# Performance work log

Measured on AMD Instinct MI355X. Metric: run time of the kernel, lower is better.

## Reference

```python
"""Hybrid chunk-streaming encoder trunk: one inference step serving two request groups.

Layer i (i = 0..DEPTH-1) applies, with pre-RMSNorm and plain residual adds:
  even i: mixer A, chunk-band multi-head attention (own chunk + 8 previous chunks of
          64 frames) with a learned per-head bias indexed by clipped relative distance;
  odd i:  mixer B, chunk-rounded sliding-window grouped-query attention (own chunk + 2
          previous chunks, covering a 128-frame window) with ALiBi slopes and learned
          per-head attention sinks;
  then a dense squared-ReLU MLP (hidden 4*D_MODEL). A final RMSNorm closes the trunk.

Inputs:
  x_prompt  (BATCH, SEQ, D_MODEL)          first frames of new streams, positions 0..SEQ-1
  x_sample  (DEC_BATCH, DEC_SEQ, D_MODEL)  next frames of running streams, positions PAST_LEN..
  cache_a_k, cache_a_v (N_A, DEC_BATCH, min(512, PAST_LEN), A_HEADS, A_HEAD_DIM)
  cache_b_k, cache_b_v (N_B, DEC_BATCH, min(128, PAST_LEN), B_KV_HEADS, B_HEAD_DIM)
  N_A = number of mixer-A layers, N_B = number of mixer-B layers.

Output tuple:
  (y_prompt (BATCH, SEQ, D_MODEL),
   y_sample (DEC_BATCH, DEC_SEQ, D_MODEL),
   state_a_k_prompt, state_a_v_prompt  (N_A, BATCH, min(512, SEQ), A_HEADS, A_HEAD_DIM),
   state_b_k_prompt, state_b_v_prompt  (N_B, BATCH, min(128, SEQ), B_KV_HEADS, B_HEAD_DIM),
   state_a_k_sample, state_a_v_sample  (N_A, DEC_BATCH, min(512, PAST_LEN), A_HEADS, A_HEAD_DIM),
   state_b_k_sample, state_b_v_sample  (N_B, DEC_BATCH, min(128, PAST_LEN), B_KV_HEADS, B_HEAD_DIM))
The sample states are the rolled buffers: the newest rows of [cache ; new rows].
"""
import functools
import jax, jax.numpy as jnp
from jax import lax
import numpy as np

D_MODEL = 2048
BATCH = 4
SEQ = 8192
DEPTH = 4
DEC_BATCH = 8
DEC_SEQ = 16
PAST_LEN = 1024

CHUNK = 64
N_MIXERS = 2
A_HEADS = 16
A_HEAD_DIM = D_MODEL // A_HEADS
A_PREV_CHUNKS = 8
A_REL_CLIP = 128
B_WINDOW = 128
B_PREV_CHUNKS = B_WINDOW // CHUNK
B_HEAD_DIM = 64
B_Q_HEADS = D_MODEL // B_HEAD_DIM
B_KV_HEADS = 8
B_GROUP = B_Q_HEADS // B_KV_HEADS
D_FF = 4 * D_MODEL
RMS_EPS = 1e-6
NEG_INF = -1e30


def _n_layers_of(kind):
    return len([i for i in range(DEPTH) if i % N_MIXERS == kind])


def _rmsnorm(x, g):
    x32 = x.astype(jnp.float32)
    y = x32 * lax.rsqrt(jnp.mean(x32 * x32, axis=-1, keepdims=True) + RMS_EPS)
    return (y * g.astype(jnp.float32)).astype(x.dtype)


def _sq_relu_mlp(h, w_up, w_down):
    return jnp.square(jax.nn.relu(h @ w_up)) @ w_down


def _relpos_bias(table, rel):
    idx = jnp.clip(rel, -A_REL_CLIP, A_REL_CLIP) + A_REL_CLIP
    return table.astype(jnp.float32)[:, idx][:, None]


def _alibi_bias(rel):
    slopes = jnp.asarray(2.0 ** (-8.0 * np.arange(1, B_Q_HEADS + 1) / B_Q_HEADS), dtype=jnp.float32)
    b = -slopes[:, None, None] * jnp.abs(rel).astype(jnp.float32)[None]
    return b.reshape((B_KV_HEADS, B_GROUP) + rel.shape)


def _attend(q, k, v, bias, valid, sinks):
    scale = q.shape[-1] ** -0.5
    s = jnp.einsum('bqhgd,bkhd->bhgqk', q, k).astype(jnp.float32) * scale + bias
    s = jnp.where(valid, s, NEG_INF)
    if sinks is not None:
        sink_col = jnp.broadcast_to(sinks.astype(jnp.float32)[None, :, :, None, None], s.shape[:-1] + (1,))
        p = jax.nn.softmax(jnp.concatenate([s, sink_col], axis=-1), axis=-1)[..., :-1]
    else:
        p = jax.nn.softmax(s, axis=-1)
    o = jnp.einsum('bhgqk,bkhd->bqhgd', p.astype(v.dtype), v)
    return o.reshape(o.shape[0], o.shape[1], -1)


def _band_prompt(q, k, v, n_prev, bias_fn, sinks):
    b, s = q.shape[:2]
    pad = n_prev * CHUNK
    band = pad + CHUNK
    kp = jnp.pad(k, ((0, 0), (pad, 0), (0, 0), (0, 0)))
    vp = jnp.pad(v, ((0, 0), (pad, 0), (0, 0), (0, 0)))
    i = jnp.arange(CHUNK)[:, None]
    j = jnp.arange(band)[None, :]
    bias = bias_fn(j - pad - i)

    def one_chunk(c):
        start = c * CHUNK
        qc = lax.dynamic_slice_in_dim(q, start, CHUNK, axis=1)
        kc = lax.dynamic_slice_in_dim(kp, start, band, axis=1)
        vc = lax.dynamic_slice_in_dim(vp, start, band, axis=1)
        valid = j >= pad - start
        return _attend(qc, kc, vc, bias, valid, sinks)

    out = lax.map(one_chunk, jnp.arange(s // CHUNK))
    return out.transpose(1, 0, 2, 3).reshape(b, s, -1)


def _band_sample(q, k_new, v_new, k_cache, v_cache, bias_fn, sinks):
    cl = k_cache.shape[1]
    t = q.shape[1]
    k = jnp.concatenate([k_cache, k_new.astype(k_cache.dtype)], axis=1)
    v = jnp.concatenate([v_cache, v_new.astype(v_cache.dtype)], axis=1)
    qpos = PAST_LEN + jnp.arange(t)
    kpos = jnp.concatenate([PAST_LEN - cl + jnp.arange(cl), PAST_LEN + jnp.arange(t)])
    rel = kpos[None, :] - qpos[:, None]
    valid = jnp.ones(rel.shape, dtype=bool)
    out = _attend(q, k, v, bias_fn(rel), valid, sinks)
    return out, k[:, t:], v[:, t:]


def _qkv_a(h, w_qkv):
    b, s = h.shape[:2]
    q, k, v = jnp.split(h @ w_qkv, 3, axis=-1)
    return (q.reshape(b, s, A_HEADS, 1, A_HEAD_DIM),
            k.reshape(b, s, A_HEADS, A_HEAD_DIM),
            v.reshape(b, s, A_HEADS, A_HEAD_DIM))


def _qkv_b(h, w_qkv):
    b, s = h.shape[:2]
    qkv = h @ w_qkv
    qd = B_Q_HEADS * B_HEAD_DIM
    kd = B_KV_HEADS * B_HEAD_DIM
    return (qkv[..., :qd].reshape(b, s, B_KV_HEADS, B_GROUP, B_HEAD_DIM),
            qkv[..., qd:qd + kd].reshape(b, s, B_KV_HEADS, B_HEAD_DIM),
            qkv[..., qd + kd:].reshape(b, s, B_KV_HEADS, B_HEAD_DIM))


def setup_inputs(seed: int = 0) -> dict:
    key = jax.random.key(seed)
    ks = jax.random.split(key, 17)
    n_a = _n_layers_of(0)
    n_b = _n_layers_of(1)
    cl_a = min(A_PREV_CHUNKS * CHUNK, PAST_LEN)
    cl_b = min(B_PREV_CHUNKS * CHUNK, PAST_LEN)
    f32 = jnp.float32

    def nrm(k, shape, scale):
        return scale * jax.random.normal(k, shape, f32)

    qkv_a_w = 3 * A_HEADS * A_HEAD_DIM
    qkv_b_w = (B_Q_HEADS + 2 * B_KV_HEADS) * B_HEAD_DIM
    return {
        'x_prompt': nrm(ks[0], (BATCH, SEQ, D_MODEL), 1.0),
        'x_sample': nrm(ks[1], (DEC_BATCH, DEC_SEQ, D_MODEL), 1.0),
        'cache_a_k': nrm(ks[2], (n_a, DEC_BATCH, cl_a, A_HEADS, A_HEAD_DIM), 1.0),
        'cache_a_v': nrm(ks[3], (n_a, DEC_BATCH, cl_a, A_HEADS, A_HEAD_DIM), 1.0),
        'cache_b_k': nrm(ks[4], (n_b, DEC_BATCH, cl_b, B_KV_HEADS, B_HEAD_DIM), 1.0),
        'cache_b_v': nrm(ks[5], (n_b, DEC_BATCH, cl_b, B_KV_HEADS, B_HEAD_DIM), 1.0),
        'norm_mix': 1.0 + nrm(ks[6], (DEPTH, D_MODEL), 0.02),
        'norm_ffn': 1.0 + nrm(ks[7], (DEPTH, D_MODEL), 0.02),
        'norm_final': 1.0 + nrm(ks[8], (D_MODEL,), 0.02),
        'a_w_qkv': nrm(ks[9], (n_a, D_MODEL, qkv_a_w), D_MODEL ** -0.5),
        'a_w_o': nrm(ks[10], (n_a, A_HEADS * A_HEAD_DIM, D_MODEL), (A_HEADS * A_HEAD_DIM) ** -0.5),
        'a_rel_bias': nrm(ks[11], (n_a, A_HEADS, 2 * A_REL_CLIP + 1), 0.5),
        'b_w_qkv': nrm(ks[12], (n_b, D_MODEL, qkv_b_w), D_MODEL ** -0.5),
        'b_w_o': nrm(ks[13], (n_b, B_Q_HEADS * B_HEAD_DIM, D_MODEL), (B_Q_HEADS * B_HEAD_DIM) ** -0.5),
        'b_sinks': nrm(ks[14], (n_b, B_Q_HEADS), 1.0),
        'w_up': nrm(ks[15], (DEPTH, D_MODEL, D_FF), D_MODEL ** -0.5),
        'w_down': nrm(ks[16], (DEPTH, D_FF, D_MODEL), D_FF ** -0.5),
    }


def reference(x_prompt, x_sample, cache_a_k, cache_a_v, cache_b_k, cache_b_v,
              norm_mix, norm_ffn, norm_final, a_w_qkv, a_w_o, a_rel_bias,
              b_w_qkv, b_w_o, b_sinks, w_up, w_down):
    xp, xs = x_prompt, x_sample
    s_len = xp.shape[1]
    a_kp, a_vp, a_ks, a_vs = [], [], [], []
    b_kp, b_vp, b_ks, b_vs = [], [], [], []
    for layer in range(DEPTH):
        slot = layer // N_MIXERS
        hp = _rmsnorm(xp, norm_mix[layer])
        hs = _rmsnorm(xs, norm_mix[layer])
        if layer % N_MIXERS == 0:
            bias_fn = functools.partial(_relpos_bias, a_rel_bias[slot])
            qp, kp, vp = _qkv_a(hp, a_w_qkv[slot])
            qs, kn, vn = _qkv_a(hs, a_w_qkv[slot])
            mp = _band_prompt(qp, kp, vp, A_PREV_CHUNKS, bias_fn, None)
            ms, nk, nv = _band_sample(qs, kn, vn, cache_a_k[slot], cache_a_v[slot], bias_fn, None)
            cl = min(A_PREV_CHUNKS * CHUNK, s_len)
            a_kp.append(kp[:, s_len - cl:])
            a_vp.append(vp[:, s_len - cl:])
            a_ks.append(nk)
            a_vs.append(nv)
            xp = xp + mp @ a_w_o[slot]
            xs = xs + ms @ a_w_o[slot]
        else:
            sinks = b_sinks[slot].reshape(B_KV_HEADS, B_GROUP)
            qp, kp, vp = _qkv_b(hp, b_w_qkv[slot])
            qs, kn, vn = _qkv_b(hs, b_w_qkv[slot])
            mp = _band_prompt(qp, kp, vp, B_PREV_CHUNKS, _alibi_bias, sinks)
            ms, nk, nv = _band_sample(qs, kn, vn, cache_b_k[slot], cache_b_v[slot], _alibi_bias, sinks)
            cl = min(B_PREV_CHUNKS * CHUNK, s_len)
            b_kp.append(kp[:, s_len - cl:])
            b_vp.append(vp[:, s_len - cl:])
            b_ks.append(nk)
            b_vs.append(nv)
            xp = xp + mp @ b_w_o[slot]
            xs = xs + ms @ b_w_o[slot]
        xp = xp + _sq_relu_mlp(_rmsnorm(xp, norm_ffn[layer]), w_up[layer], w_down[layer])
        xs = xs + _sq_relu_mlp(_rmsnorm(xs, norm_ffn[layer]), w_up[layer], w_down[layer])
    y_prompt = _rmsnorm(xp, norm_final)
    y_sample = _rmsnorm(xs, norm_final)
    return (y_prompt, y_sample,
            jnp.stack(a_kp), jnp.stack(a_vp), jnp.stack(b_kp), jnp.stack(b_vp),
            jnp.stack(a_ks), jnp.stack(a_vs), jnp.stack(b_ks), jnp.stack(b_vs))
```

## Files before the change

### kernel.hip

```cpp
#include <hip/hip_runtime.h>
#include <cstdio>
#include <cstdint>
template <int K> __device__ __forceinline__ float xl_swz(float v) { return __builtin_bit_cast(float, __builtin_amdgcn_ds_swizzle(__builtin_bit_cast(int, v), (K << 10) | 0x1f)); }
__device__ __forceinline__ void xl_swap32(float& a, float& b) { asm volatile("s_nop 1\n\tv_permlane32_swap_b32 %0, %1" : "+v"(a), "+v"(b)); }
__device__ __forceinline__ float xl_add32(float v) { float a = v, b = v; xl_swap32(a, b); return a + b; }
__device__ __forceinline__ float xl_max32(float v) { float a = v, b = v; xl_swap32(a, b); return fmaxf(a, b); }
__device__ __forceinline__ float xl_wave_sum(float v) { v += xl_swz<1>(v); v += xl_swz<2>(v); v += xl_swz<4>(v); v += xl_swz<8>(v); v += xl_swz<16>(v); return xl_add32(v); }
__device__ __forceinline__ float xl_wave_max(float v) { v = fmaxf(v, xl_swz<1>(v)); v = fmaxf(v, xl_swz<2>(v)); v = fmaxf(v, xl_swz<4>(v)); v = fmaxf(v, xl_swz<8>(v)); v = fmaxf(v, xl_swz<16>(v)); return xl_max32(v); }
namespace pg8 {
#define PG8_LAS __attribute__((address_space(3)))
typedef unsigned short bf16_t;
typedef short bf16x8 __attribute__((ext_vector_type(8)));
typedef float f32x4 __attribute__((ext_vector_type(4)));
typedef unsigned u32x4 __attribute__((ext_vector_type(4)));
constexpr int BM = 256, BK = 64, HALF = 128, HTB = HALF * BK * 2  , STAGE_BYTES = 8 * HTB, NXCD = 8, WGM = 8;

__host__ __device__ __forceinline__ int lds_byte(int r, int c) { const int st = (r >> 4) * 2 + (c >> 5), rr = r & 15, cc = c & 31, ob = rr * 64 + cc * 2; return st * 1024 + (ob ^ (((ob >> 9) & 1) << 5)); }
__host__ __device__ __forceinline__ void stage_rc(int b, int& R, int& C) { const int st = b / 1024, sb = b % 1024, swz = sb ^ (((sb >> 9) & 1) << 5); R = (st >> 1) * 16 + swz / 64; C = (st & 1) * 32 + (swz % 64) / 2; }
__host__ __device__ __forceinline__ int perm32(int rho) { const int n = rho >> 4, i = rho & 15; return 8 * (i >> 2) + 4 * n + (i & 3); }

struct Unit { int pm, pn; };
struct Gemm { const bf16_t* A; const bf16_t* Bt; int M, N, K; };

struct StaticOrder {
// ... 4 lines not shown
        int wgid = (int)L; { const int q = nwg / NXCD, r = nwg % NXCD, xcd = wgid % NXCD, off = wgid / NXCD; wgid = (xcd < r ? xcd * (q + 1) : r * (q + 1) + (xcd - r) * q) + off; }
        const int nig = WGM * nN, gid = wgid / nig, fm = gid * WGM, gsz = (nM - fm) < WGM ? (nM - fm) : WGM;
        u.pm = fm + ((wgid % nig) % gsz); u.pn = (wgid % nig) / gsz; return true;
    }
    __device__ __forceinline__ void a_ready(const Unit&) const {}
    __device__ __forceinline__ void done(const Unit&) const {}
};

__device__ __forceinline__ unsigned cvt_pk_bf16(float lo, float hi) { unsigned r; asm volatile("v_cvt_pk_bf16_f32 %0, %1, %2" : "=v"(r) : "v"(lo), "v"(hi)); return r; }
typedef float f32x2 __attribute__((ext_vector_type(2)));
__device__ __forceinline__ float row_rstd(const float* SS, int row, int fq) {
    const f32x4* p = (const f32x4*)(SS + (size_t)row * 32 + fq * 8); const f32x4 a = p[0], b = p[1];
    float s = ((a[0] + a[1]) + (a[2] + a[3])) + ((b[0] + b[1]) + (b[2] + b[3]));
    s += xl_swz<16>(s); s = xl_add32(s);
    return __builtin_amdgcn_rsqf(s * (1.0f / 2048.0f) + 1e-6f);
}
constexpr int ROWS_P = 32768, ROWS_R = 32896;
constexpr size_t WS_XB_ = (size_t)361 << 20, WS_SS0_ = (size_t)490 << 20, WS_SS1_ = (size_t)495 << 20, WS_Q_ = (size_t)500 << 20, WS_K_ = (size_t)629 << 20, WS_V_ = (size_t)758 << 20;
template <bool ISB> struct EpiQKV {
    static constexpr bool PERM = true, AFTER_DRAIN = false;
    unsigned char* ws; float* out; int pr;
    __device__ __forceinline__ void operator()(const f32x4 (&acc)[2][2][4][2], const Unit& u, int wr, int wc, int fr, int fq) const {
        constexpr int nkv = ISB ? 512 : 2048, CL = ISB ? 128 : 512;
        constexpr float qscale = (ISB ? 0.125f : 0.08838834764831845f) * 1.4426950408889634f;
        constexpr size_t OKP = ISB ? 84148224 : 67371008, OVP = ISB ? 84672512 : 75759616, OKS = ISB ? 118751232 : 85196800, OVS = ISB ? 119799808 : 101974016;
        const float* SS = (const float*)(ws + WS_SS0_);
        const int colt = u.pn * BM; const int region = colt < 2048 ? 0 : (colt < 2048 + nkv ? 1 : 2);
        const int cbase = (region == 0 ? colt : (region == 1 ? colt - 2048 : colt - 2048 - nkv)) + wc * 32 + 8 * fq;
        bf16_t* const ob = (bf16_t*)(ws + (region == 0 ? WS_Q_ : (region == 1 ? WS_K_ : WS_V_))); const int ld = region == 0 ? 2048 : nkv;
        float* const stp = out + (region == 1 ? OKP : OVP) + (size_t)pr * 4 * CL * nkv; float* const sts = out + (region == 1 ? OKS : OVS) + (size_t)pr * 8 * CL * nkv;
        const float sc = region == 0 ? qscale : 1.0f;
#pragma unroll
        for (int ai = 0; ai < 2; ++ai)
#pragma unroll
            for (int m = 0; m < 4; ++m) {
                const int row = u.pm * BM + ai * HALF + wr * 64 + m * 16 + fr;
                const float rs = row_rstd(SS, row, fq) * sc;
                int srow = -1;
                if (region != 0) {
                    if (row < ROWS_P) { const int t = row & 8191, b = row >> 13; if (t >= 8192 - CL) srow = b * CL + (t - (8192 - CL)); }
                    else if (row < ROWS_R) { const int r = row - ROWS_P; srow = (r >> 4) * CL + (CL - 16 + (r & 15)); }
                }
                float* const sp = row < ROWS_P ? stp : sts;
#pragma unroll
                for (int bj = 0; bj < 2; ++bj) {
                    const f32x4 v0 = acc[ai][bj][m][0] * rs, v1 = acc[ai][bj][m][1] * rs; const int col = cbase + bj * HALF;
                    u32x4 w; w.x = cvt_pk_bf16(v0[0], v0[1]); w.y = cvt_pk_bf16(v0[2], v0[3]); w.z = cvt_pk_bf16(v1[0], v1[1]); w.w = cvt_pk_bf16(v1[2], v1[3]);
                    *(u32x4*)(ob + (size_t)row * ld + col) = w;
                    if (srow >= 0) { float* d = sp + (size_t)srow * nkv + col; *(f32x4*)d = v0; *(f32x4*)(d + 4) = v1; }
                }
            }
    }
};
struct EpiRes {
    static constexpr bool PERM = true, AFTER_DRAIN = false;
    const float* xin_p; const float* xin_s; float* xout; unsigned char* ws; int sssel;
    __device__ __forceinline__ void operator()(const f32x4 (&acc)[2][2][4][2], const Unit& u, int wr, int wc, int fr, int fq) const {
        const int col0 = u.pn * BM + wc * 32 + 8 * fq; bf16_t* const XB = (bf16_t*)(ws + WS_XB_); float* const SSout = (float*)(ws + (sssel ? WS_SS1_ : WS_SS0_));
#pragma unroll
        for (int ai = 0; ai < 2; ++ai)
#pragma unroll
            for (int m = 0; m < 4; ++m) {
                const int row = u.pm * BM + ai * HALF + wr * 64 + m * 16 + fr; const bool valid = row < ROWS_R;
                const float* xr = row < ROWS_P ? xin_p + (size_t)row * 2048 : xin_s + (size_t)(row - ROWS_P) * 2048;
                float ssq = 0.f;
                if (valid) {
#pragma unroll
                    for (int bj = 0; bj < 2; ++bj) { const int col = col0 + bj * HALF;
                        f32x4 a = *(const f32x4*)(xr + col), b = *(const f32x4*)(xr + col + 4);
                        a = a + acc[ai][bj][m][0]; b = b + acc[ai][bj][m][1];
                        *(f32x4*)(xout + (size_t)row * 2048 + col) = a; *(f32x4*)(xout + (size_t)row * 2048 + col + 4) = b;
                        u32x4 w; w.x = cvt_pk_bf16(a[0], a[1]); w.y = cvt_pk_bf16(a[2], a[3]); w.z = cvt_pk_bf16(b[0], b[1]); w.w = cvt_pk_bf16(b[2], b[3]);
                        *(u32x4*)(XB + (size_t)row * 2048 + col) = w;
                        ssq += ((a[0] * a[0] + a[1] * a[1]) + (a[2] * a[2] + a[3] * a[3])) + ((b[0] * b[0] + b[1] * b[1]) + (b[2] * b[2] + b[3] * b[3])); }
                }
                ssq += xl_swz<16>(ssq); ssq = xl_add32(ssq);
                if (fq == 0) SSout[(size_t)row * 32 + u.pn * 4 + wc] = ssq;
            }
    }
};
struct EpiUp {
    static constexpr bool PERM = true, AFTER_DRAIN = false;
    unsigned char* ws;
    __device__ __forceinline__ void operator()(const f32x4 (&acc)[2][2][4][2], const Unit& u, int wr, int wc, int fr, int fq) const {
        const int col0 = u.pn * BM + wc * 32 + 8 * fq; bf16_t* const H = (bf16_t*)(ws + WS_Q_); const float* const SS = (const float*)(ws + WS_SS1_);
#pragma unroll
        for (int ai = 0; ai < 2; ++ai)
#pragma unroll
            for (int m = 0; m < 4; ++m) {
                const int row = u.pm * BM + ai * HALF + wr * 64 + m * 16 + fr;
                const float rs = row_rstd(SS, row, fq);
#pragma unroll
                for (int bj = 0; bj < 2; ++bj) {
                    f32x4 v0 = acc[ai][bj][m][0] * rs, v1 = acc[ai][bj][m][1] * rs;
#pragma unroll
                    for (int e = 0; e < 4; ++e) { const float a = fmaxf(v0[e], 0.f), b = fmaxf(v1[e], 0.f); v0[e] = a * a; v1[e] = b * b; }
                    u32x4 w; w.x = cvt_pk_bf16(v0[0], v0[1]); w.y = cvt_pk_bf16(v0[2], v0[3]); w.z = cvt_pk_bf16(v1[0], v1[1]); w.w = cvt_pk_bf16(v1[2], v1[3]);
                    *(u32x4*)(H + (size_t)row * 8192 + col0 + bj * HALF) = w;
                }
            }
    }
};
template <class Epi, class Sched, bool ALIGN_EPI = false, bool SP2 = false>
__device__ __forceinline__ void gemm_phase(PG8_LAS unsigned char* lds, const Gemm g, const Sched& S, const Epi& E, const int tid_in) {
    int tid_ = tid_in; asm volatile("" : "+v"(tid_));
    const int tid = tid_, wid = __builtin_amdgcn_readfirstlane(tid >> 6), lane = tid & 63, wr = wid >> 2, wc = wid & 3, fr = lane & 15, fq = lane >> 4;
    const int K = g.K, nt = K / BK;
    unsigned voffA[2], voffB[2];
#pragma unroll
    for (int i = 0; i < 2; ++i) { int R, C; stage_rc(tid * 16 + i * 8192, R, C); const int Rb = Epi::PERM ? ((R & ~31) + perm32(R & 31)) : R;
        voffA[i] = (unsigned)(R * K + C) * 2u; voffB[i] = (unsigned)(Rb * K + C) * 2u; }
    const size_t kstep = (size_t)(BK * 2);
    const size_t hstep = (size_t)HALF * K * 2;
    const size_t tstep = 2 * hstep;
    const unsigned ldsw = (unsigned)wid * 1024u;
    const int aoff = lds_byte(wr * 64 + fr, fq * 8), boff = lds_byte(wc * 32 + fr, fq * 8);
#define PG8_SA(b, h) (((b) * 2 + (h)) * HTB)
#define PG8_SB(b, h) ((4 + (b) * 2 + (h)) * HTB)
#define PG8_STAGE(bufoff, gbase, voff) do { _Pragma("unroll") for (int _i = 0; _i < 2; ++_i) \
        __builtin_amdgcn_global_load_lds((const unsigned*)((const char*)(gbase) + (voff)[_i]), (PG8_LAS unsigned*)(lds + (bufoff) + ldsw + _i * 8192), 16, 0, 0); } while (0)
#define PG8_LDA(dst, b, h) do { _Pragma("unroll") for (int m = 0; m < 4; ++m) _Pragma("unroll") for (int k = 0; k < 2; ++k) dst[m][k] = *(const PG8_LAS bf16x8*)(lds + PG8_SA(b, h) + aoff + m * 2048 + k * 1024); } while (0)
#define PG8_LDB(dst, b, h) do { _Pragma("unroll") for (int n = 0; n < 2; ++n) _Pragma("unroll") for (int k = 0; k < 2; ++k) dst[n][k] = *(const PG8_LAS bf16x8*)(lds + PG8_SB(b, h) + boff + n * 2048 + k * 1024); } while (0)
#define PG8_MMA(ai, bj, At, Bt) do { __builtin_amdgcn_s_setprio(1); _Pragma("unroll") for (int m = 0; m < 4; ++m) _Pragma("unroll") for (int n = 0; n < 2; ++n) _Pragma("unroll") for (int k = 0; k < 2; ++k) \
        acc[ai][bj][m][n] = __builtin_amdgcn_mfma_f32_16x16x32_bf16(Bt[n][k], At[m][k], acc[ai][bj][m][n], 0, 0, 0); __builtin_amdgcn_s_setprio(0); } while (0)
#define PG8_WAIT_V(n) asm volatile("s_waitcnt vmcnt(" #n ")" ::: "memory")
#define PG8_WAIT_L(n) asm volatile("s_waitcnt lgkmcnt(" #n ")" ::: "memory")
#define PG8_BAR __builtin_amdgcn_s_barrier()
#define PG8_SCHED __builtin_amdgcn_sched_barrier(0)
// ... 301 lines not shown
#pragma unroll 2
            for (int d4 = 0; d4 < HD / 4; ++d4) { const f32x4v kv = *(const f32x4v*)(kp + d4 * 4);
#pragma unroll
                for (int j = 0; j < 16; ++j) { const f32x4v q4 = *(const ALAS f32x4v*)(qs + j * HD + d4 * 4); acc[j] += (kv[0] * q4[0] + kv[1] * q4[1]) + (kv[2] * q4[2] + kv[3] * q4[3]); } } }
        else { const bf16* kp = Kb + (row0 + (k - CL)) * KVW + kvh * HD;
#pragma unroll 2
            for (int d4 = 0; d4 < HD / 4; ++d4) { const u32x2 kw = *(const u32x2*)(kp + d4 * 4);
                const float k0 = __uint_as_float(kw[0] << 16), k1 = __uint_as_float(kw[0] & 0xffff0000u), k2 = __uint_as_float(kw[1] << 16), k3 = __uint_as_float(kw[1] & 0xffff0000u);
#pragma unroll
                for (int j = 0; j < 16; ++j) { const f32x4v q4 = *(const ALAS f32x4v*)(qs + j * HD + d4 * 4); acc[j] += (k0 * q4[0] + k1 * q4[1]) + (k2 * q4[2] + k3 * q4[3]); } } }
        const int kpos = k < CL ? PAST - CL + k : PAST + (k - CL);
#pragma unroll
        for (int j = 0; j < 16; ++j) { const int rel = kpos - (PAST + j); float bias;
            if constexpr (ISA) { int idx = rel < -128 ? -128 : (rel > 128 ? 128 : rel); bias = aux[idx + 128] * LOG2E; } else { bias = -slope2 * fabsf((float)rel); }
            S[j * NKP + k] = acc[j] + bias; }
    }
    __syncthreads();
#pragma unroll
    for (int jj = 0; jj < 2; ++jj) { const int j = 2 * wid + jj;
        float m = -1e30f; for (int k = lane; k < NK; k += 64) m = fmaxf(m, S[j * NKP + k]);
        m = xl_wave_max(m);
        float s = 0.f; for (int k = lane; k < NK; k += 64) { const float e = __builtin_amdgcn_exp2f(S[j * NKP + k] - m); S[j * NKP + k] = e; s += e; }
        s = xl_wave_sum(s);
        if constexpr (!ISA) s += __builtin_amdgcn_exp2f(aux[qh] * LOG2E - m);
        if (lane == 0) inv[j] = 1.0f / s; }
    __syncthreads();
    constexpr int TPR = HD / 4;
    if (tid < 16 * TPR) { const int j = tid / TPR, d4 = (tid % TPR) * 4; f32x4v o = {0.f, 0.f, 0.f, 0.f};
        const float* vp = cache_v + (size_t)sb * CL * KVW + kvh * HD + d4;
#pragma unroll 8
        for (int k = 0; k < CL; ++k) { const float p = S[j * NKP + k]; const f32x4v v4 = *(const f32x4v*)(vp + (size_t)k * KVW); o = o + v4 * p; }
        const bf16* vn = Vb + row0 * KVW + kvh * HD + d4;
        for (int k = 0; k < 16; ++k) { const float p = S[j * NKP + CL + k]; const u32x2 vw = *(const u32x2*)(vn + (size_t)k * KVW);
            f32x4v v4 = {__uint_as_float(vw[0] << 16), __uint_as_float(vw[0] & 0xffff0000u), __uint_as_float(vw[1] << 16), __uint_as_float(vw[1] & 0xffff0000u)}; o = o + v4 * p; }
        const float il = inv[j]; u32x2 w; w[0] = cvtpk(o[0] * il, o[1] * il); w[1] = cvtpk(o[2] * il, o[3] * il);
        *(u32x2*)(Ob + (row0 + j) * 2048 + qh * HD + d4) = w; }
    __syncthreads();
}
#undef SBAR
#undef ALAS
}
constexpr int NWAVES = 8;
#ifndef MK_ONE_LAUNCH
#define MK_ONE_LAUNCH 1
#endif
constexpr int DM = 2048, FF = 8192, SEQ = 8192, NBATCH = 4, MP = NBATCH * SEQ, MS = 128, MR = MP + MS, MPAD = 33024;
constexpr int NPH = 22;
constexpr size_t MiB = 1u << 20;
constexpr size_t WS_CTL = 0, CTL_ZERO_BYTES = 1 * MiB;
constexpr size_t WS_WQA = 1 * MiB, WS_WOA = 49 * MiB, WS_WQB = 65 * MiB, WS_WOB = 89 * MiB, WS_WUP = 105 * MiB, WS_WDN = 233 * MiB;
constexpr size_t WS_XB = 361 * MiB;
constexpr size_t WS_SS0 = 490 * MiB, WS_SS1 = 495 * MiB;
constexpr size_t WS_ACT = 500 * MiB;
constexpr size_t WS_Q = WS_ACT, WS_K = WS_ACT + 129 * MiB, WS_V = WS_ACT + 258 * MiB, WS_END = WS_ACT + 516 * MiB;
static_assert((size_t)MPAD * DM * 2 == 129 * MiB && (size_t)MPAD * FF * 2 == 516 * MiB, "buffer sizes");
constexpr int CW_TMO = 0, CW_BAR = 4096;
constexpr size_t O_Y = 0, O_AKP = 67371008, O_AVP = 75759616, O_BKP = 84148224, O_BVP = 84672512, O_AKS = 85196800, O_AVS = 101974016, O_BKS = 118751232, O_BVS = 119799808, O_END = 120848384;
constexpr int RING_BYTES = 131072, MISC_OFF = RING_BYTES + 320, LDS_BYTES = 147456;

#define GAS __attribute__((address_space(1)))
#define LAS __attribute__((address_space(3)))
typedef unsigned short bf16;
typedef unsigned v4u __attribute__((ext_vector_type(4)));
typedef unsigned v2u __attribute__((ext_vector_type(2)));
typedef float f32x4 __attribute__((ext_vector_type(4)));
typedef GAS unsigned gu32;
#define RLX_AGENT __ATOMIC_RELAXED, __HIP_MEMORY_SCOPE_AGENT
#define LDS_WAIT() asm volatile("s_waitcnt lgkmcnt(0)" ::: "memory")
#define VM_WAIT() asm volatile("s_waitcnt vmcnt(0)" ::: "memory")
__device__ __forceinline__ unsigned f2bf(float f) { unsigned u = __builtin_bit_cast(unsigned, f); return (u + 0x7fffu + ((u >> 16) & 1u)) >> 16; }
__device__ __forceinline__ unsigned pk2(float lo, float hi) { return f2bf(lo) | (f2bf(hi) << 16); }
#define XB_TMO      128
#define XB_XCNT(j)  (256  + 64 * (j))
#define XB_XSUB(j)  (1280 + 64 * (j))
#define XB_XGEN(j)  (2304 + 64 * (j))
#define XB_TOP      3328
#define XB_TOPGEN   3392
#define XCD_BAR_WORDS 3456
#define XB_SPIN_CAP (1u << 18)

__device__ __forceinline__ unsigned xb_ld(unsigned* p)              { return __hip_atomic_load(p, __ATOMIC_RELAXED, __HIP_MEMORY_SCOPE_AGENT); }
__device__ __forceinline__ unsigned xb_add(unsigned* p, unsigned v) { return __hip_atomic_fetch_add(p, v, __ATOMIC_RELAXED, __HIP_MEMORY_SCOPE_AGENT); }
__device__ __forceinline__ unsigned xb_xcc_id() { return (unsigned)__builtin_amdgcn_s_getreg((3 << 11) | 20) & 0xFu; }
#define XB_SPIN(cond, bar) do { unsigned _sp = 0; while (cond) { __builtin_amdgcn_s_sleep(1); \
    if ((++_sp & 255u) == 0u) { if (xb_ld(&(bar)[XB_TMO])) break; if (_sp > XB_SPIN_CAP) { atomicAdd(&(bar)[XB_TMO], 1u); break; } } } } while (0)

struct XcdBarrier {
    unsigned* bar; unsigned x;
    volatile LAS unsigned* st;
};

__device__ __forceinline__ XcdBarrier xcd_barrier_post(unsigned* bar, volatile LAS unsigned* st) {
    XcdBarrier b; b.bar = bar; b.x = xb_xcc_id(); b.st = st;
    if (threadIdx.x == 0) (void)xb_add(&bar[XB_XCNT(b.x)], 1u);
    return b;
}
__device__ __forceinline__ void xcd_barrier_complete(unsigned* bar, unsigned x, unsigned& nloc, unsigned& nx) {
    const unsigned G = gridDim.x * gridDim.y * gridDim.z;
    unsigned sum, cnt, mine, sp = 0u;
    for (;;) {
        sum = 0u; cnt = 0u; mine = 0u;
#pragma unroll
        for (unsigned j = 0; j < 16; ++j) { const unsigned c = xb_ld(&bar[XB_XCNT(j)]); sum += c; cnt += (c > 0u) ? 1u : 0u; mine = (j == x) ? c : mine; }
        if (sum == G) break;
        __builtin_amdgcn_s_sleep(1);
        if ((++sp & 255u) == 0u) { if (xb_ld(&bar[XB_TMO])) break; if (sp > XB_SPIN_CAP) { atomicAdd(&bar[XB_TMO], 1u); break; } }
    }
// ... 56 lines not shown
}
__device__ __forceinline__ void p0_prologue(Frame& F, const int wave0) {
    KARGS();
    int tid_ = (wave0 << 6) | opaque_lane(), bid_ = blockIdx.x, G_ = gridDim.x; asm volatile("" : "+v"(tid_), "+s"(bid_), "+s"(G_));
    struct { int tid, lane, wave, vcu, G; } L; L.tid = tid_; L.lane = tid_ & 63; L.wave = __builtin_amdgcn_readfirstlane(tid_ >> 6); L.G = G_; L.vcu = (G_ % 8 == 0) ? (bid_ % 8) * (G_ / 8) + bid_ / 8 : bid_;
    unsigned char* const ws = WSP(); float* const out = OUTP();
    LAS float* scr = (LAS float*)(F.lds + L.wave * 16384);
    const int gw = L.vcu * NWAVES + L.wave, NGW = L.G * NWAVES;
    constexpr int I_AQ = 32 * 192, I_O = 32 * 64, I_BQ = 32 * 96, I_UP = 32 * 256, I_DN = 128 * 64;
    constexpr int E0 = 2 * I_AQ, E1 = E0 + 2 * I_O, E2 = E1 + 2 * I_BQ, E3 = E2 + 2 * I_O, E4 = E3 + 4 * I_UP, E5 = E4 + 4 * I_DN;
    for (int it = gw; it < E5; it += NGW) {
        if (it < E0) { const int s = it / I_AQ, r = it % I_AQ; p0_transpose_item(FPTR(P_AWQKV) + (size_t)s * 2048 * 6144, FPTR(P_NMIX) + (2 * s) * 2048, 2048, 6144, (bf16*)(ws + WS_WQA + (size_t)s * 24 * MiB), scr, r, L.lane); }
        else if (it < E1) { const int q = it - E0, s = q / I_O, r = q % I_O; p0_transpose_item(FPTR(P_AWO) + (size_t)s * 2048 * 2048, nullptr, 2048, 2048, (bf16*)(ws + WS_WOA + (size_t)s * 8 * MiB), scr, r, L.lane); }
        else if (it < E2) { const int q = it - E1, s = q / I_BQ, r = q % I_BQ; p0_transpose_item(FPTR(P_BWQKV) + (size_t)s * 2048 * 3072, FPTR(P_NMIX) + (2 * s + 1) * 2048, 2048, 3072, (bf16*)(ws + WS_WQB + (size_t)s * 12 * MiB), scr, r, L.lane); }
        else if (it < E3) { const int q = it - E2, s = q / I_O, r = q % I_O; p0_transpose_item(FPTR(P_BWO) + (size_t)s * 2048 * 2048, nullptr, 2048, 2048, (bf16*)(ws + WS_WOB + (size_t)s * 8 * MiB), scr, r, L.lane); }
        else if (it < E4) { const int q = it - E3, s = q / I_UP, r = q % I_UP; p0_transpose_item(FPTR(P_WUP) + (size_t)s * 2048 * 8192, FPTR(P_NFFN) + s * 2048, 2048, 8192, (bf16*)(ws + WS_WUP + (size_t)s * 32 * MiB), scr, r, L.lane); }
        else { const int q = it - E4, s = q / I_DN, r = q % I_DN; p0_transpose_item(FPTR(P_WDN) + (size_t)s * 8192 * 2048, nullptr, 8192, 2048, (bf16*)(ws + WS_WDN + (size_t)s * 32 * MiB), scr, r, L.lane); }
    }
    bf16* XB = (bf16*)(ws + WS_XB); float* SS0 = (float*)(ws + WS_SS0); const float* const xp_ = FPTR(P_XP); const float* const xs_ = FPTR(P_XS);
    for (int m = gw; m < MPAD; m += NGW) {
        GAS v2u* o8 = (GAS v2u*)(XB + (size_t)m * DM) + L.lane;
        if (m < MR) {
            const float* xrow = m < MP ? xp_ + (size_t)m * DM : xs_ + (size_t)(m - MP) * DM;
            const GAS f32x4* xr = (const GAS f32x4*)xrow + L.lane;
            f32x4 v[8]; float s = 0.f;
#pragma unroll
            for (int j = 0; j < 8; ++j) { v[j] = xr[64 * j]; s += (v[j][0] * v[j][0] + v[j][1] * v[j][1]) + (v[j][2] * v[j][2] + v[j][3] * v[j][3]); }
            s = wave_sum(s);
#pragma unroll
            for (int j = 0; j < 8; ++j) { v2u w; w.x = pk2(v[j][0], v[j][1]); w.y = pk2(v[j][2], v[j][3]); o8[64 * j] = w; }
            if (L.lane < 32) SS0[(size_t)m * 32 + L.lane] = L.lane == 0 ? s : 0.f;
        } else {
#pragma unroll
            for (int j = 0; j < 8; ++j) { v2u w; w.x = 0u; w.y = 0u; o8[64 * j] = w; }
            if (L.lane < 32) SS0[(size_t)m * 32 + L.lane] = 0.f;
        }
    }
    {
        const float* const cak_ = FPTR(P_CAK); const float* const cav_ = FPTR(P_CAV); const float* const cbk_ = FPTR(P_CBK); const float* const cbv_ = FPTR(P_CBV);
        const size_t gt = (size_t)bid_ * (NWAVES * 64) + L.tid, NT = (size_t)L.G * NWAVES * 64;
        constexpr size_t A_BLK4 = 512 * 512, A_CP4 = 496 * 512, A_TOT = 16 * A_CP4;
        for (size_t i = gt; i < 2 * A_TOT; i += NT) { const bool isv = i >= A_TOT; const size_t q = isv ? i - A_TOT : i, blk = q / A_CP4, off = q % A_CP4;
            const f32x4* src = (const f32x4*)(isv ? cav_ : cak_) + blk * A_BLK4 + 16 * 512 + off;
            f32x4* dst = (f32x4*)(out + (isv ? O_AVS : O_AKS)) + blk * A_BLK4 + off; *dst = *src; }
        constexpr size_t B_BLK4 = 128 * 128, B_CP4 = 112 * 128, B_TOT = 16 * B_CP4;
        for (size_t i = gt; i < 2 * B_TOT; i += NT) { const bool isv = i >= B_TOT; const size_t q = isv ? i - B_TOT : i, blk = q / B_CP4, off = q % B_CP4;
            const f32x4* src = (const f32x4*)(isv ? cbv_ : cbk_) + blk * B_BLK4 + 16 * 128 + off;
            f32x4* dst = (f32x4*)(out + (isv ? O_BVS : O_BKS)) + blk * B_BLK4 + off; *dst = *src; }
    }
}
__device__ __forceinline__ void final_norm(Frame& F, const int wave0) {
    KARGS();
    int tid_ = (wave0 << 6) | opaque_lane(), bid_ = blockIdx.x, G_ = gridDim.x; asm volatile("" : "+v"(tid_), "+s"(bid_), "+s"(G_));
    struct { int tid, lane, wave, vcu, G; } L; L.tid = tid_; L.lane = tid_ & 63; L.wave = __builtin_amdgcn_readfirstlane(tid_ >> 6); L.G = G_; L.vcu = (G_ % 8 == 0) ? (bid_ % 8) * (G_ / 8) + bid_ / 8 : bid_;
    float* const out = OUTP(); const float* const nfin_ = FPTR(P_NFIN);
    const int gw = L.vcu * NWAVES + L.wave, NGW = L.G * NWAVES;
    f32x4 g[8];
#pragma unroll
    for (int j = 0; j < 8; ++j) g[j] = ((const GAS f32x4*)nfin_)[L.lane + 64 * j];
    for (int m = gw; m < MR; m += NGW) {
        GAS f32x4* xr = (GAS f32x4*)(out + (size_t)m * DM) + L.lane;
        f32x4 v[8]; float s = 0.f;
#pragma unroll
        for (int j = 0; j < 8; ++j) { v[j] = xr[64 * j]; s += (v[j][0] * v[j][0] + v[j][1] * v[j][1]) + (v[j][2] * v[j][2] + v[j][3] * v[j][3]); }
        const float rs = 1.0f / sqrtf(wave_sum(s) * (1.0f / DM) + 1e-6f);
#pragma unroll
        for (int j = 0; j < 8; ++j) xr[64 * j] = v[j] * rs * g[j];
    }
}

struct Args { const float* in[17]; float* out; unsigned char* ws; int pr_lo, pr_hi; };
template <int SITE> __global__ void __launch_bounds__(NWAVES * 64, 2) mk_fwd(Args args) {
    extern __shared__ __attribute__((aligned(16))) unsigned char lds[];
    Frame F;
    F.lds = (LAS unsigned char*)lds;
    F.MISC = (volatile LAS unsigned*)(F.lds + MISC_OFF);
    for (int u = threadIdx.x; u < (LDS_BYTES - RING_BYTES) / 4; u += NWAVES * 64) ((LAS unsigned*)(F.lds + RING_BYTES))[u] = 0u;
    __syncthreads();
    constexpr bool ALL = SITE < 0;
    const int wave0 = __builtin_amdgcn_readfirstlane(threadIdx.x >> 6);
    XcdBarrier bar; bar.bar = nullptr; bar.x = 0; bar.st = nullptr;
    if constexpr (ALL) { KARGS(); bar = xcd_barrier_post((unsigned*)(WSP() + WS_CTL) + CW_BAR, F.MISC + 8); }
#ifndef PHM
#define PHM 0xFFFF
#endif
#define ON(b) (((PHM >> (b)) & 1) && (ALL || SITE == (b)))
#define SEAM() do { if constexpr (ALL) { XcdBarrier b_ = bar; asm volatile("" : "+s"(b_.bar)); xcd_barrier(b_); } } while (0)
#define OTID(name) int name = (wave0 << 6) | opaque_lane(); asm volatile("" : "+v"(name))
#define SITE_IDS() KARGS(); OTID(otid); (void)otid; int bid = blockIdx.x, G = gridDim.x; asm volatile("" : "+s"(bid), "+s"(G)); const int vcu = (G % 8 == 0) ? (bid % 8) * (G / 8) + bid / 8 : bid; (void)vcu
    LAS char* const alds = (LAS char*)F.lds;

    if (ON(0)) { p0_prologue(F, wave0); } SEAM();

    for (int pr = args.pr_lo; pr < args.pr_hi; ++pr) {
        if (ON(1)) {
            SITE_IDS();
            unsigned char* const ws = WSP();
            pg8::Gemm g{(const bf16*)(ws + WS_XB), (const bf16*)(ws + WS_WQA + (size_t)pr * 24 * MiB), MPAD, 6144, 2048}; pg8::StaticOrder S; S.init(MPAD, 6144, G, bid);
            pg8::EpiQKV<false> E{ws, OUTP(), pr};
            pg8::gemm_phase<pg8::EpiQKV<false>, pg8::StaticOrder, true, true>(F.lds, g, S, E, otid);
        } SEAM();
        if (ON(2)) {
            SITE_IDS();
            unsigned char* const ws = WSP(); bf16* const QB = (bf16*)(ws + WS_Q); const bf16* const KB = (const bf16*)(ws + WS_K); const bf16* const VB = (const bf16*)(ws + WS_V);
            const float* rel = FPTR(P_AREL) + (size_t)pr * 16 * 257;
            for (int su = vcu; su < 128; su += G)
                att::sample_attn_unit<128, 512, true>(otid, su >> 4, su & 15, QB, KB, VB, QB, FPTR(P_CAK) + (size_t)pr * 8 * 512 * 2048, FPTR(P_CAV) + (size_t)pr * 8 * 512 * 2048, rel + (su & 15) * 257, alds);
            OTID(otid2);
            for (int u = vcu; u < 2048; u += G) { const int bh = u >> 5, qb = u & 31;
                att::attnA_unit(otid2, bh >> 4, bh & 15, qb, QB, KB, VB, QB, rel + (bh & 15) * 257, alds); }
            __syncthreads();
        } SEAM();
        if (ON(3)) {
            SITE_IDS();
            unsigned char* const ws = WSP(); float* const out = OUTP();
            pg8::Gemm g{(const bf16*)(ws + WS_Q), (const bf16*)(ws + WS_WOA + (size_t)pr * 8 * MiB), MPAD, 2048, 2048}; pg8::StaticOrder S; S.init(MPAD, 2048, G, bid);
            pg8::EpiRes E{pr == 0 ? FPTR(P_XP) : out, pr == 0 ? FPTR(P_XS) : out + (size_t)MP * DM, out, ws, 1};
            pg8::gemm_phase<pg8::EpiRes, pg8::StaticOrder, true, true>(F.lds, g, S, E, otid);
        } SEAM();
        if (ON(4)) {
            SITE_IDS();
            unsigned char* const ws = WSP();
            pg8::Gemm g{(const bf16*)(ws + WS_XB), (const bf16*)(ws + WS_WUP + (size_t)(2 * pr) * 32 * MiB), MPAD, 8192, 2048}; pg8::StaticOrder S; S.init(MPAD, 8192, G, bid);
            pg8::EpiUp E{ws};
            pg8::gemm_phase<pg8::EpiUp, pg8::StaticOrder, true, true>(F.lds, g, S, E, otid);
        } SEAM();
        if (ON(5)) {
            SITE_IDS();
            unsigned char* const ws = WSP(); float* const out = OUTP();
            pg8::Gemm g{(const bf16*)(ws + WS_ACT), (const bf16*)(ws + WS_WDN + (size_t)(2 * pr) * 32 * MiB), MPAD, 2048, 8192}; pg8::StaticOrder S; S.init(MPAD, 2048, G, bid);
            pg8::EpiRes E{out, out + (size_t)MP * DM, out, ws, 0};
            pg8::gemm_phase<pg8::EpiRes, pg8::StaticOrder, true, true>(F.lds, g, S, E, otid);
        } SEAM();
        if (ON(6)) {
            SITE_IDS();
            unsigned char* const ws = WSP();
            pg8::Gemm g{(const bf16*)(ws + WS_XB), (const bf16*)(ws + WS_WQB + (size_t)pr * 12 * MiB), MPAD, 3072, 2048}; pg8::StaticOrder S; S.init(MPAD, 3072, G, bid);
            pg8::EpiQKV<true> E{ws, OUTP(), pr};
            pg8::gemm_phase<pg8::EpiQKV<true>, pg8::StaticOrder, true, true>(F.lds, g, S, E, otid);
        } SEAM();
        if (ON(7)) {
            SITE_IDS();
            unsigned char* const ws = WSP(); bf16* const QB = (bf16*)(ws + WS_Q); const bf16* const KB = (const bf16*)(ws + WS_K); const bf16* const VB = (const bf16*)(ws + WS_V);
            const float* sinks = FPTR(P_BSINK) + pr * 32;
            for (int su = vcu; su < 256; su += G)
                att::sample_attn_unit<64, 128, false>(otid, su >> 5, su & 31, QB, KB, VB, QB, FPTR(P_CBK) + (size_t)pr * 8 * 128 * 512, FPTR(P_CBV) + (size_t)pr * 8 * 128 * 512, sinks, alds);
            OTID(otid2);
            for (int u = vcu; u < 256; u += G) { const int bk = u >> 3, run = u & 7;
                att::attnB_unit(otid2, bk >> 3, bk & 7, run, QB, KB, VB, QB, sinks, alds); }
            __syncthreads();
        } SEAM();
        if (ON(8)) {
            SITE_IDS();
            unsigned char* const ws = WSP(); float* const out = OUTP();
            pg8::Gemm g{(const bf16*)(ws + WS_Q), (const bf16*)(ws + WS_WOB + (size_t)pr * 8 * MiB), MPAD, 2048, 2048}; pg8::StaticOrder S; S.init(MPAD, 2048, G, bid);
            pg8::EpiRes E{out, out + (size_t)MP * DM, out, ws, 1};
            pg8::gemm_phase<pg8::EpiRes, pg8::StaticOrder, true, true>(F.lds, g, S, E, otid);
        } SEAM();
        if (ON(9)) {
            SITE_IDS();
            unsigned char* const ws = WSP();
            pg8::Gemm g{(const bf16*)(ws + WS_XB), (const bf16*)(ws + WS_WUP + (size_t)(2 * pr + 1) * 32 * MiB), MPAD, 8192, 2048}; pg8::StaticOrder S; S.init(MPAD, 8192, G, bid);
            pg8::EpiUp E{ws};
            pg8::gemm_phase<pg8::EpiUp, pg8::StaticOrder, true, true>(F.lds, g, S, E, otid);
        } SEAM();
        if (ON(10)) {
            SITE_IDS();
            unsigned char* const ws = WSP(); float* const out = OUTP();
            pg8::Gemm g{(const bf16*)(ws + WS_ACT), (const bf16*)(ws + WS_WDN + (size_t)(2 * pr + 1) * 32 * MiB), MPAD, 2048, 8192}; pg8::StaticOrder S; S.init(MPAD, 2048, G, bid);
            pg8::EpiRes E{out, out + (size_t)MP * DM, out, ws, 0};
            pg8::gemm_phase<pg8::EpiRes, pg8::StaticOrder, true, true>(F.lds, g, S, E, otid);
        } SEAM();
    }
    if (ON(11)) final_norm(F, wave0);
#undef ON
#undef SEAM
}

extern "C" void kernel_launch(void* const* d_in, const int* in_sizes, int n_in, void* d_out, int out_size, void* d_ws, size_t ws_size, hipStream_t stream) {
    static int grid = 0;
    if (grid == 0) {
        if (n_in != 17 || in_sizes[0] != MP * DM || (size_t)out_size != O_END || ws_size < WS_END) { fprintf(stderr, "kernel_launch: unexpected shapes (n_in %d, in0 %d, out %d, ws %zu)\n", n_in, n_in > 0 ? in_sizes[0] : -1, out_size, ws_size); grid = -1; return; }
        int dev = 0, cus = 0, per_cu = 0;
        if (hipGetDevice(&dev) != hipSuccess || hipDeviceGetAttribute(&cus, hipDeviceAttributeMultiprocessorCount, dev) != hipSuccess) { grid = -1; return; }
#if MK_ONE_LAUNCH
        if (hipFuncSetAttribute((const void*)mk_fwd<-1>, hipFuncAttributeMaxDynamicSharedMemorySize, LDS_BYTES) != hipSuccess) { fprintf(stderr, "kernel_launch: hipFuncSetAttribute failed\n"); grid = -1; return; }
        if (hipOccupancyMaxActiveBlocksPerMultiprocessor(&per_cu, (const void*)mk_fwd<-1>, NWAVES * 64, LDS_BYTES) != hipSuccess || per_cu < 1) { fprintf(stderr, "kernel_launch: occupancy query reports %d workgroups per CU\n", per_cu); grid = -1; return; }
#else
#define SETATTR(s) (hipFuncSetAttribute((const void*)mk_fwd<s>, hipFuncAttributeMaxDynamicSharedMemorySize, LDS_BYTES) == hipSuccess)
        if (!(SETATTR(0) && SETATTR(1) && SETATTR(2) && SETATTR(3) && SETATTR(4) && SETATTR(5) && SETATTR(6) && SETATTR(7) && SETATTR(8) && SETATTR(9) && SETATTR(10) && SETATTR(11))) { fprintf(stderr, "kernel_launch: hipFuncSetAttribute failed\n"); grid = -1; return; }
        per_cu = 1;
#endif
        (void)hipGetLastError();
        grid = cus;
    }
    if (grid < 0) return;
    if (hipMemsetAsync((char*)d_ws + WS_CTL, 0, CTL_ZERO_BYTES, stream) != hipSuccess) return;
    Args a{};
    for (int i = 0; i < 17; ++i) a.in[i] = (const float*)d_in[i];
    a.out = (float*)d_out; a.ws = (unsigned char*)d_ws;
#if MK_ONE_LAUNCH
    a.pr_lo = 0; a.pr_hi = 2;
    hipLaunchKernelGGL(mk_fwd<-1>, dim3(grid), dim3(NWAVES * 64), LDS_BYTES, stream, a);
#else
#define LAUNCH_SITE(s, p0, p1) do { a.pr_lo = (p0); a.pr_hi = (p1); hipLaunchKernelGGL(mk_fwd<s>, dim3(grid), dim3(NWAVES * 64), LDS_BYTES, stream, a); } while (0)
    LAUNCH_SITE(0, 0, 0);
    for (int p = 0; p < 2; ++p) { LAUNCH_SITE(1, p, p + 1); LAUNCH_SITE(2, p, p + 1); LAUNCH_SITE(3, p, p + 1); LAUNCH_SITE(4, p, p + 1); LAUNCH_SITE(5, p, p + 1);
                                  LAUNCH_SITE(6, p, p + 1); LAUNCH_SITE(7, p, p + 1); LAUNCH_SITE(8, p, p + 1); LAUNCH_SITE(9, p, p + 1); LAUNCH_SITE(10, p, p + 1); }
    LAUNCH_SITE(11, 0, 0);
#endif
    const hipError_t le = hipPeekAtLastError();
    if (le != hipSuccess) fprintf(stderr, "kernel_launch: launch failed: %s\n", hipGetErrorName(le));
}
```

Before: 13.96 ms.

## Keep residual stream in bf16 workspace instead of fp32 output buffer

The residual-add epilogue now reads the previous residual from the bf16 XB buffer, adds the GEMM accumulator, and writes bf16 back in place. It no longer reads and writes an fp32 copy in the output buffer, and the sum of squares for the next RMSNorm is computed from the rounded values. Attention output goes to a separate WS_O buffer instead of overwriting Q, and the final norm reads the bf16 residual and writes fp32 output. This removes the fp32 residual load/store traffic from every residual epilogue, at the cost of accumulating the residual stream in bf16, which adds rounding error across layers.

```diff
diff --git a/kernel.hip b/kernel.hip
--- a/kernel.hip
+++ b/kernel.hip
@@ -80,28 +80,27 @@
             }
     }
 };
+__device__ __forceinline__ float bf_lo(unsigned w) { return __builtin_bit_cast(float, w << 16); }
+__device__ __forceinline__ float bf_hi(unsigned w) { return __builtin_bit_cast(float, w & 0xffff0000u); }
 struct EpiRes {
     static constexpr bool PERM = true, AFTER_DRAIN = false;
-    const float* xin_p; const float* xin_s; float* xout; unsigned char* ws; int sssel;
+    unsigned char* ws; int sssel;
     __device__ __forceinline__ void operator()(const f32x4 (&acc)[2][2][4][2], const Unit& u, int wr, int wc, int fr, int fq) const {
         const int col0 = u.pn * BM + wc * 32 + 8 * fq; bf16_t* const XB = (bf16_t*)(ws + WS_XB_); float* const SSout = (float*)(ws + (sssel ? WS_SS1_ : WS_SS0_));
 #pragma unroll
         for (int ai = 0; ai < 2; ++ai)
 #pragma unroll
             for (int m = 0; m < 4; ++m) {
-                const int row = u.pm * BM + ai * HALF + wr * 64 + m * 16 + fr; const bool valid = row < ROWS_R;
-                const float* xr = row < ROWS_P ? xin_p + (size_t)row * 2048 : xin_s + (size_t)(row - ROWS_P) * 2048;
+                const int row = u.pm * BM + ai * HALF + wr * 64 + m * 16 + fr;
                 float ssq = 0.f;
-                if (valid) {
-#pragma unroll
-                    for (int bj = 0; bj < 2; ++bj) { const int col = col0 + bj * HALF;
-                        f32x4 a = *(const f32x4*)(xr + col), b = *(const f32x4*)(xr + col + 4);
-                        a = a + acc[ai][bj][m][0]; b = b + acc[ai][bj][m][1];
-                        *(f32x4*)(xout + (size_t)row * 2048 + col) = a; *(f32x4*)(xout + (size_t)row * 2048 + col + 4) = b;
-                        u32x4 w; w.x = cvt_pk_bf16(a[0], a[1]); w.y = cvt_pk_bf16(a[2], a[3]); w.z = cvt_pk_bf16(b[0], b[1]); w.w = cvt_pk_bf16(b[2], b[3]);
-                        *(u32x4*)(XB + (size_t)row * 2048 + col) = w;
-                        ssq += ((a[0] * a[0] + a[1] * a[1]) + (a[2] * a[2] + a[3] * a[3])) + ((b[0] * b[0] + b[1] * b[1]) + (b[2] * b[2] + b[3] * b[3])); }
-                }
+#pragma unroll
+                for (int bj = 0; bj < 2; ++bj) { u32x4* const px = (u32x4*)(XB + (size_t)row * 2048 + col0 + bj * HALF);
+                    const u32x4 xo = *px; const f32x4 a0 = acc[ai][bj][m][0], a1 = acc[ai][bj][m][1];
+                    u32x4 w; w.x = cvt_pk_bf16(bf_lo(xo.x) + a0[0], bf_hi(xo.x) + a0[1]); w.y = cvt_pk_bf16(bf_lo(xo.y) + a0[2], bf_hi(xo.y) + a0[3]);
+                    w.z = cvt_pk_bf16(bf_lo(xo.z) + a1[0], bf_hi(xo.z) + a1[1]); w.w = cvt_pk_bf16(bf_lo(xo.w) + a1[2], bf_hi(xo.w) + a1[3]);
+                    *px = w;
+                    const float r0 = bf_lo(w.x), r1 = bf_hi(w.x), r2 = bf_lo(w.y), r3 = bf_hi(w.y), r4 = bf_lo(w.z), r5 = bf_hi(w.z), r6 = bf_lo(w.w), r7 = bf_hi(w.w);
+                    ssq += ((r0 * r0 + r1 * r1) + (r2 * r2 + r3 * r3)) + ((r4 * r4 + r5 * r5) + (r6 * r6 + r7 * r7)); }
                 ssq += xl_swz<16>(ssq); ssq = xl_add32(ssq);
                 if (fq == 0) SSout[(size_t)row * 32 + u.pn * 4 + wc] = ssq;
             }
@@ -509,7 +508,7 @@
 constexpr size_t WS_XB = 361 * MiB;
 constexpr size_t WS_SS0 = 490 * MiB, WS_SS1 = 495 * MiB;
 constexpr size_t WS_ACT = 500 * MiB;
-constexpr size_t WS_Q = WS_ACT, WS_K = WS_ACT + 129 * MiB, WS_V = WS_ACT + 258 * MiB, WS_END = WS_ACT + 516 * MiB;
+constexpr size_t WS_Q = WS_ACT, WS_K = WS_ACT + 129 * MiB, WS_V = WS_ACT + 258 * MiB, WS_O = WS_ACT + 387 * MiB, WS_END = WS_ACT + 516 * MiB;
 static_assert((size_t)MPAD * DM * 2 == 129 * MiB && (size_t)MPAD * FF * 2 == 516 * MiB, "buffer sizes");
 constexpr int CW_TMO = 0, CW_BAR = 4096;
 constexpr size_t O_Y = 0, O_AKP = 67371008, O_AVP = 75759616, O_BKP = 84148224, O_BVP = 84672512, O_AKS = 85196800, O_AVS = 101974016, O_BKS = 118751232, O_BVS = 119799808, O_END = 120848384;
@@ -672,20 +671,26 @@
 __device__ __forceinline__ void final_norm(Frame& F, const int wave0) {
     KARGS();
     int tid_ = (wave0 << 6) | opaque_lane(), bid_ = blockIdx.x, G_ = gridDim.x; asm volatile("" : "+v"(tid_), "+s"(bid_), "+s"(G_));
-    struct { int tid, lane, wave, vcu, G; } L; L.tid = tid_; L.lane = tid_ & 63; L.wave = __builtin_amdgcn_readfirstlane(tid_ >> 6); L.G = G_; L.vcu = (G_ % 8 == 0) ? (bid_ % 8) * (G_ / 8) + bid_ / 8 : bid_;
-    float* const out = OUTP(); const float* const nfin_ = FPTR(P_NFIN);
-    const int gw = L.vcu * NWAVES + L.wave, NGW = L.G * NWAVES;
-    f32x4 g[8];
-#pragma unroll
-    for (int j = 0; j < 8; ++j) g[j] = ((const GAS f32x4*)nfin_)[L.lane + 64 * j];
+    const int lane = tid_ & 63, wave = __builtin_amdgcn_readfirstlane(tid_ >> 6), vcu = (G_ % 8 == 0) ? (bid_ % 8) * (G_ / 8) + bid_ / 8 : bid_;
+    float* const out = OUTP(); const float* const nfin_ = FPTR(P_NFIN); const bf16* const XB = (const bf16*)(WSP() + WS_XB);
+    const int gw = vcu * NWAVES + wave, NGW = G_ * NWAVES;
+    f32x4 g[4][2];
+#pragma unroll
+    for (int j = 0; j < 4; ++j) { g[j][0] = *(const GAS f32x4*)(nfin_ + 512 * j + 8 * lane); g[j][1] = *(const GAS f32x4*)(nfin_ + 512 * j + 8 * lane + 4); }
     for (int m = gw; m < MR; m += NGW) {
-        GAS f32x4* xr = (GAS f32x4*)(out + (size_t)m * DM) + L.lane;
-        f32x4 v[8]; float s = 0.f;
-#pragma unroll
-        for (int j = 0; j < 8; ++j) { v[j] = xr[64 * j]; s += (v[j][0] * v[j][0] + v[j][1] * v[j][1]) + (v[j][2] * v[j][2] + v[j][3] * v[j][3]); }
+        const GAS v4u* xr = (const GAS v4u*)(XB + (size_t)m * DM) + lane;
+        v4u w[4]; float s = 0.f; f32x4 v[4][2];
+#pragma unroll
+        for (int j = 0; j < 4; ++j) w[j] = xr[64 * j];
+#pragma unroll
+        for (int j = 0; j < 4; ++j) { v[j][0] = (f32x4){__uint_as_float(w[j].x << 16), __uint_as_float(w[j].x & 0xffff0000u), __uint_as_float(w[j].y << 16), __uint_as_float(w[j].y & 0xffff0000u)};
+            v[j][1] = (f32x4){__uint_as_float(w[j].z << 16), __uint_as_float(w[j].z & 0xffff0000u), __uint_as_float(w[j].w << 16), __uint_as_float(w[j].w & 0xffff0000u)};
+#pragma unroll
+            for (int h = 0; h < 2; ++h) s += (v[j][h][0] * v[j][h][0] + v[j][h][1] * v[j][h][1]) + (v[j][h][2] * v[j][h][2] + v[j][h][3] * v[j][h][3]); }
         const float rs = 1.0f / sqrtf(wave_sum(s) * (1.0f / DM) + 1e-6f);
-#pragma unroll
-        for (int j = 0; j < 8; ++j) xr[64 * j] = v[j] * rs * g[j];
+        GAS f32x4* yr = (GAS f32x4*)(out + (size_t)m * DM + 8 * lane);
+#pragma unroll
+        for (int j = 0; j < 4; ++j) { yr[128 * j] = v[j][0] * rs * g[j][0]; yr[128 * j + 1] = v[j][1] * rs * g[j][1]; }
     }
 }
 
@@ -722,20 +727,20 @@
         } SEAM();
         if (ON(2)) {
             SITE_IDS();
-            unsigned char* const ws = WSP(); bf16* const QB = (bf16*)(ws + WS_Q); const bf16* const KB = (const bf16*)(ws + WS_K); const bf16* const VB = (const bf16*)(ws + WS_V);
+            unsigned char* const ws = WSP(); const bf16* const QB = (const bf16*)(ws + WS_Q); bf16* const OB = (bf16*)(ws + WS_O); const bf16* const KB = (const bf16*)(ws + WS_K); const bf16* const VB = (const bf16*)(ws + WS_V);
             const float* rel = FPTR(P_AREL) + (size_t)pr * 16 * 257;
             for (int su = vcu; su < 128; su += G)
-                att::sample_attn_unit<128, 512, true>(otid, su >> 4, su & 15, QB, KB, VB, QB, FPTR(P_CAK) + (size_t)pr * 8 * 512 * 2048, FPTR(P_CAV) + (size_t)pr * 8 * 512 * 2048, rel + (su & 15) * 257, alds);
+                att::sample_attn_unit<128, 512, true>(otid, su >> 4, su & 15, QB, KB, VB, OB, FPTR(P_CAK) + (size_t)pr * 8 * 512 * 2048, FPTR(P_CAV) + (size_t)pr * 8 * 512 * 2048, rel + (su & 15) * 257, alds);
             OTID(otid2);
             for (int u = vcu; u < 2048; u += G) { const int bh = u >> 5, qb = u & 31;
-                att::attnA_unit(otid2, bh >> 4, bh & 15, qb, QB, KB, VB, QB, rel + (bh & 15) * 257, alds); }
+                att::attnA_unit(otid2, bh >> 4, bh & 15, qb, QB, KB, VB, OB, rel + (bh & 15) * 257, alds); }
             __syncthreads();
         } SEAM();
         if (ON(3)) {
             SITE_IDS();
-            unsigned char* const ws = WSP(); float* const out = OUTP();
-            pg8::Gemm g{(const bf16*)(ws + WS_Q), (const bf16*)(ws + WS_WOA + (size_t)pr * 8 * MiB), MPAD, 2048, 2048}; pg8::StaticOrder S; S.init(MPAD, 2048, G, bid);
-            pg8::EpiRes E{pr == 0 ? FPTR(P_XP) : out, pr == 0 ? FPTR(P_XS) : out + (size_t)MP * DM, out, ws, 1};
+            unsigned char* const ws = WSP();
+            pg8::Gemm g{(const bf16*)(ws + WS_O), (const bf16*)(ws + WS_WOA + (size_t)pr * 8 * MiB), MPAD, 2048, 2048}; pg8::StaticOrder S; S.init(MPAD, 2048, G, bid);
+            pg8::EpiRes E{ws, 1};
             pg8::gemm_phase<pg8::EpiRes, pg8::StaticOrder, true, true>(F.lds, g, S, E, otid);
         } SEAM();
         if (ON(4)) {
@@ -747,9 +752,9 @@
         } SEAM();
         if (ON(5)) {
             SITE_IDS();
-            unsigned char* const ws = WSP(); float* const out = OUTP();
+            unsigned char* const ws = WSP();
             pg8::Gemm g{(const bf16*)(ws + WS_ACT), (const bf16*)(ws + WS_WDN + (size_t)(2 * pr) * 32 * MiB), MPAD, 2048, 8192}; pg8::StaticOrder S; S.init(MPAD, 2048, G, bid);
-            pg8::EpiRes E{out, out + (size_t)MP * DM, out, ws, 0};
+            pg8::EpiRes E{ws, 0};
             pg8::gemm_phase<pg8::EpiRes, pg8::StaticOrder, true, true>(F.lds, g, S, E, otid);
         } SEAM();
         if (ON(6)) {
@@ -761,20 +766,20 @@
         } SEAM();
         if (ON(7)) {
             SITE_IDS();
-            unsigned char* const ws = WSP(); bf16* const QB = (bf16*)(ws + WS_Q); const bf16* const KB = (const bf16*)(ws + WS_K); const bf16* const VB = (const bf16*)(ws + WS_V);
+            unsigned char* const ws = WSP(); const bf16* const QB = (const bf16*)(ws + WS_Q); bf16* const OB = (bf16*)(ws + WS_O); const bf16* const KB = (const bf16*)(ws + WS_K); const bf16* const VB = (const bf16*)(ws + WS_V);
             const float* sinks = FPTR(P_BSINK) + pr * 32;
             for (int su = vcu; su < 256; su += G)
-                att::sample_attn_unit<64, 128, false>(otid, su >> 5, su & 31, QB, KB, VB, QB, FPTR(P_CBK) + (size_t)pr * 8 * 128 * 512, FPTR(P_CBV) + (size_t)pr * 8 * 128 * 512, sinks, alds);
+                att::sample_attn_unit<64, 128, false>(otid, su >> 5, su & 31, QB, KB, VB, OB, FPTR(P_CBK) + (size_t)pr * 8 * 128 * 512, FPTR(P_CBV) + (size_t)pr * 8 * 128 * 512, sinks, alds);
             OTID(otid2);
             for (int u = vcu; u < 256; u += G) { const int bk = u >> 3, run = u & 7;
-                att::attnB_unit(otid2, bk >> 3, bk & 7, run, QB, KB, VB, QB, sinks, alds); }
+                att::attnB_unit(otid2, bk >> 3, bk & 7, run, QB, KB, VB, OB, sinks, alds); }
             __syncthreads();
         } SEAM();
         if (ON(8)) {
             SITE_IDS();
-            unsigned char* const ws = WSP(); float* const out = OUTP();
-            pg8::Gemm g{(const bf16*)(ws + WS_Q), (const bf16*)(ws + WS_WOB + (size_t)pr * 8 * MiB), MPAD, 2048, 2048}; pg8::StaticOrder S; S.init(MPAD, 2048, G, bid);
-            pg8::EpiRes E{out, out + (size_t)MP * DM, out, ws, 1};
+            unsigned char* const ws = WSP();
+            pg8::Gemm g{(const bf16*)(ws + WS_O), (const bf16*)(ws + WS_WOB + (size_t)pr * 8 * MiB), MPAD, 2048, 2048}; pg8::StaticOrder S; S.init(MPAD, 2048, G, bid);
+            pg8::EpiRes E{ws, 1};
             pg8::gemm_phase<pg8::EpiRes, pg8::StaticOrder, true, true>(F.lds, g, S, E, otid);
         } SEAM();
         if (ON(9)) {
@@ -786,9 +791,9 @@
         } SEAM();
         if (ON(10)) {
             SITE_IDS();
-            unsigned char* const ws = WSP(); float* const out = OUTP();
+            unsigned char* const ws = WSP();
             pg8::Gemm g{(const bf16*)(ws + WS_ACT), (const bf16*)(ws + WS_WDN + (size_t)(2 * pr + 1) * 32 * MiB), MPAD, 2048, 8192}; pg8::StaticOrder S; S.init(MPAD, 2048, G, bid);
-            pg8::EpiRes E{out, out + (size_t)MP * DM, out, ws, 0};
+            pg8::EpiRes E{ws, 0};
             pg8::gemm_phase<pg8::EpiRes, pg8::StaticOrder, true, true>(F.lds, g, S, E, otid);
         } SEAM();
     }
```

Result: faster. 13.31 ms (-4.6%).
